# Performance work log

Measured on AMD Instinct MI355X. Metric: run time of the kernel, lower is better.

## Reference

```python
"""One inference step of a 4-layer hybrid causal decoder trunk, run for a prompt group and a sample group that share every parameter array.

Layer l (sandwich RMSNorm around every sub-layer; post-norm output added to the residual):
  x += 0.5 * post(SwiGLU_a(pre(x)))                          (macaron half-step FFN #1)
  even l: x += post(W_out[ B*conv3(C*h) | pool_mix(u) ])     (A short gated conv || B multi-scale pooling)
          with [h | C | B | u] = W_in pre(x)  (one combined input projection)
  odd  l: x += post(W_o SWA_GQA_sinks(pre(x)))               (C: sliding-window GQA, T5 relative bias, sinks)
  x += 0.5 * post(SwiGLU_b(pre(x)))                          (macaron half-step FFN #2)

Inputs:
  x_prompt   (BATCH, SEQ, D_MODEL)          positions 0..SEQ-1
  x_sample   (DEC_BATCH, DEC_SEQ, D_MODEL)  positions PAST_LEN..PAST_LEN+DEC_SEQ-1
  state_conv (N_EVEN, DEC_BATCH, CONV_K-1, D_CONV)       last 2 conv-input rows (C*h) per even layer
  state_pool (N_EVEN, DEC_BATCH, POOL_CTX, D_POOL)       last 15 pooling-input rows (u) per even layer
  cache_k    (N_ODD, DEC_BATCH, KV_BUF, N_KV_HEADS, HEAD_DIM)  last KV_BUF keys per odd layer
  cache_v    (N_ODD, DEC_BATCH, KV_BUF, N_KV_HEADS, HEAD_DIM)  last KV_BUF values per odd layer
  followed by the weights.

Returns (y_prompt, y_sample,
         conv_prompt (N_EVEN, BATCH, 2, D_CONV), pool_prompt (N_EVEN, BATCH, 15, D_POOL),
         k_prompt (N_ODD, BATCH, KV_BUF, N_KV_HEADS, HEAD_DIM), v_prompt (same),
         conv_sample (N_EVEN, DEC_BATCH, 2, D_CONV), pool_sample (N_EVEN, DEC_BATCH, 15, D_POOL),
         k_sample (N_ODD, DEC_BATCH, KV_BUF, N_KV_HEADS, HEAD_DIM), v_sample (same))
with y_prompt (BATCH, SEQ, D_MODEL) and y_sample (DEC_BATCH, DEC_SEQ, D_MODEL).
"""
import math
import jax, jax.numpy as jnp
from jax import lax

D_MODEL = 2048
BATCH = 4
SEQ = 2048
DEPTH = 4
DEC_BATCH = 32
DEC_SEQ = 8
PAST_LEN = 16384

N_EVEN = (DEPTH + 1) // 2
N_ODD = DEPTH // 2
D_FF = ((8 * D_MODEL // 3 + 127) // 128) * 128
D_CONV = D_MODEL // 2
CONV_K = 3
D_POOL = D_MODEL // 2
POOL_WINDOWS = (2, 4, 8, 16)
N_POOL_GROUPS = len(POOL_WINDOWS)
POOL_GW = D_POOL // N_POOL_GROUPS
POOL_CTX = max(POOL_WINDOWS) - 1
HEAD_DIM = 64
N_HEADS = D_MODEL // HEAD_DIM
N_KV_HEADS = N_HEADS // 8
GQ = N_HEADS // N_KV_HEADS
WINDOW = 128
BLOCK = WINDOW
KV_BUF = min(WINDOW, PAST_LEN)
ATTN_SCALE = HEAD_DIM ** -0.5
N_BUCKETS = 32
MAX_DISTANCE = 128
EPS = 1e-6
NEG = -1e30


def rms_norm(x, g):
    xf = x.astype(jnp.float32)
    y = xf * lax.rsqrt(jnp.mean(xf * xf, axis=-1, keepdims=True) + EPS)
    return (y * g.astype(jnp.float32)).astype(x.dtype)


def swiglu(x, w_in, w_out):
    gate, up = jnp.split(x @ w_in, 2, axis=-1)
    return (jax.nn.silu(gate) * up) @ w_out


def short_conv(v, ctx, w):
    L = v.shape[1]
    ext = jnp.concatenate([ctx.astype(v.dtype), v], axis=1)
    y = w[0] * ext[:, 0:L]
    for k in range(1, CONV_K):
        y = y + w[k] * ext[:, k:k + L]
    return y, ext[:, -(CONV_K - 1):]


def pool_mix(u, ctx, p0, w_grp, scale):
    N, L, _ = u.shape
    ext = jnp.concatenate([ctx.astype(u.dtype), u], axis=1)
    extf = ext.astype(jnp.float32)
    cs = jnp.concatenate([jnp.zeros((N, 1, D_POOL), jnp.float32), jnp.cumsum(extf, axis=1)], axis=1)
    end = cs[:, POOL_CTX + 1:POOL_CTX + 1 + L]
    pos = p0 + jnp.arange(L)
    uf = u.astype(jnp.float32)
    outs = []
    for gi, w in enumerate(POOL_WINDOWS):
        c0, c1 = gi * POOL_GW, (gi + 1) * POOL_GW
        start = cs[:, POOL_CTX + 1 - w:POOL_CTX + 1 - w + L, c0:c1]
        cnt = jnp.minimum(w, pos + 1).astype(jnp.float32)[None, :, None]
        outs.append((end[..., c0:c1] - start) / cnt - uf[..., c0:c1])
    d = jnp.stack(outs, axis=2).astype(u.dtype)
    y = jnp.einsum('nlgc,gcd->nlgd', d, w_grp).reshape(N, L, D_POOL)
    return y * scale, ext[:, -POOL_CTX:]


def t5_bucket(dist):
    max_exact = N_BUCKETS // 2
    n = jnp.maximum(dist, 0)
    ratio = jnp.log(jnp.maximum(n, 1).astype(jnp.float32) / max_exact) / math.log(MAX_DISTANCE / max_exact)
    large = jnp.minimum(max_exact + (ratio * (N_BUCKETS - max_exact)).astype(jnp.int32), N_BUCKETS - 1)
    return jnp.where(n < max_exact, n, large)


def sink_attend(q, k, v, dist, valid, sinks, rel_bias):
    Qn, Sn = dist.shape
    s = jnp.einsum('nbqkgd,nbskd->nbkgqs', q, k, preferred_element_type=jnp.float32) * ATTN_SCALE
    bias = rel_bias[t5_bucket(dist)].astype(jnp.float32)
    s = s + bias.transpose(2, 0, 1).reshape(N_KV_HEADS, GQ, Qn, Sn)
    s = jnp.where(valid[None, :, None, None], s, NEG)
    sink = sinks.astype(jnp.float32).reshape(N_KV_HEADS, GQ)[:, :, None, None]
    m = jnp.maximum(jnp.max(s, axis=-1, keepdims=True), sink)
    p = jnp.exp(s - m)
    p = p / (jnp.sum(p, axis=-1, keepdims=True) + jnp.exp(sink - m))
    return jnp.einsum('nbkgqs,nbskd->nbqkgd', p.astype(v.dtype), v)


def attn_prompt(q, k, v, sinks, rel_bias):
    N, L = q.shape[:2]
    nb = L // BLOCK
    qb = q.reshape(N, nb, BLOCK, N_KV_HEADS, GQ, HEAD_DIM)

    def band(t):
        tb = t.reshape(N, nb, BLOCK, N_KV_HEADS, HEAD_DIM)
        prev = jnp.concatenate([jnp.zeros_like(tb[:, :1]), tb[:, :-1]], axis=1)
        return jnp.concatenate([prev, tb], axis=2)

    qi = jnp.arange(BLOCK)[:, None]
    sj = jnp.arange(2 * BLOCK)[None, :]
    dist = BLOCK + qi - sj
    blk = jnp.arange(nb)[:, None, None]
    valid = (dist >= 0) & (dist <= WINDOW) & ((blk - 1) * BLOCK + sj >= 0)
    o = sink_attend(qb, band(k), band(v), dist, valid, sinks, rel_bias)
    return o.reshape(N, L, N_HEADS * HEAD_DIM)


def attn_sample(q, k, v, k_ctx, v_ctx, sinks, rel_bias):
    N, L = q.shape[:2]
    W = k_ctx.shape[1]
    kk = jnp.concatenate([k_ctx.astype(k.dtype), k], axis=1)
    vv = jnp.concatenate([v_ctx.astype(v.dtype), v], axis=1)
    qi = jnp.arange(L)[:, None]
    sj = jnp.arange(W + L)[None, :]
    dist = qi + W - sj
    valid = ((dist >= 0) & (dist <= WINDOW))[None]
    o = sink_attend(q.reshape(N, 1, L, N_KV_HEADS, GQ, HEAD_DIM), kk[:, None], vv[:, None],
                    dist, valid, sinks, rel_bias)
    return o.reshape(N, L, N_HEADS * HEAD_DIM), kk[:, -W:], vv[:, -W:]


def _trunk(x, conv_ctx, pool_ctx, k_ctx, v_ctx, p0, prompt, norm_g, w_ffn_in, w_ffn_out,
           w_mix_in, conv_w, pool_w, pool_scale, w_mix_out, w_qkv, w_o, attn_sinks, rel_bias):
    new_conv, new_pool, new_k, new_v = [], [], [], []
    for i in range(DEPTH):
        g = norm_g[i]
        x = x + 0.5 * rms_norm(swiglu(rms_norm(x, g[0]), w_ffn_in[i, 0], w_ffn_out[i, 0]), g[1])
        h = rms_norm(x, g[2])
        j = i // 2
        if i % 2 == 0:
            z = h @ w_mix_in[j]
            hc, gc, gb, u = jnp.split(z, [D_CONV, 2 * D_CONV, 3 * D_CONV], axis=-1)
            yc, cc = short_conv(gc * hc, conv_ctx[j], conv_w[j])
            yp, pc = pool_mix(u, pool_ctx[j], p0, pool_w[j], pool_scale[j])
            mix = jnp.concatenate([gb * yc, yp], axis=-1) @ w_mix_out[j]
            new_conv.append(cc)
            new_pool.append(pc)
        else:
            n, l = h.shape[:2]
            q, k, v = jnp.split(h @ w_qkv[j], [N_HEADS * HEAD_DIM, (N_HEADS + N_KV_HEADS) * HEAD_DIM], axis=-1)
            k = k.reshape(n, l, N_KV_HEADS, HEAD_DIM)
            v = v.reshape(n, l, N_KV_HEADS, HEAD_DIM)
            if prompt:
                att = attn_prompt(q, k, v, attn_sinks[j], rel_bias)
                kc, vc = k[:, -KV_BUF:], v[:, -KV_BUF:]
            else:
                att, kc, vc = attn_sample(q, k, v, k_ctx[j], v_ctx[j], attn_sinks[j], rel_bias)
            mix = att @ w_o[j]
            new_k.append(kc)
            new_v.append(vc)
        x = x + rms_norm(mix, g[3])
        x = x + 0.5 * rms_norm(swiglu(rms_norm(x, g[4]), w_ffn_in[i, 1], w_ffn_out[i, 1]), g[5])
    return x, jnp.stack(new_conv), jnp.stack(new_pool), jnp.stack(new_k), jnp.stack(new_v)


def setup_inputs(seed: int = 0) -> dict:
    key = jax.random.key(seed)
    ks = jax.random.split(key, 18)

    def nrm(k, shape, scale):
        return jax.random.normal(k, shape, jnp.float32) * scale

    return {
        "x_prompt": nrm(ks[0], (BATCH, SEQ, D_MODEL), 1.0),
        "x_sample": nrm(ks[1], (DEC_BATCH, DEC_SEQ, D_MODEL), 1.0),
        "state_conv": nrm(ks[2], (N_EVEN, DEC_BATCH, CONV_K - 1, D_CONV), 1.0),
        "state_pool": nrm(ks[3], (N_EVEN, DEC_BATCH, POOL_CTX, D_POOL), 1.0),
        "cache_k": nrm(ks[4], (N_ODD, DEC_BATCH, KV_BUF, N_KV_HEADS, HEAD_DIM), 1.0),
        "cache_v": nrm(ks[5], (N_ODD, DEC_BATCH, KV_BUF, N_KV_HEADS, HEAD_DIM), 1.0),
        "norm_g": 1.0 + nrm(ks[6], (DEPTH, 6, D_MODEL), 0.05),
        "w_ffn_in": nrm(ks[7], (DEPTH, 2, D_MODEL, 2 * D_FF), D_MODEL ** -0.5),
        "w_ffn_out": nrm(ks[8], (DEPTH, 2, D_FF, D_MODEL), D_FF ** -0.5),
        "w_mix_in": nrm(ks[9], (N_EVEN, D_MODEL, 3 * D_CONV + D_POOL), D_MODEL ** -0.5),
        "conv_w": nrm(ks[10], (N_EVEN, CONV_K, D_CONV), CONV_K ** -0.5),
        "pool_w": nrm(ks[11], (N_EVEN, N_POOL_GROUPS, POOL_GW, POOL_GW), POOL_GW ** -0.5),
        "pool_scale": 1.0 + nrm(ks[12], (N_EVEN, D_POOL), 0.1),
        "w_mix_out": nrm(ks[13], (N_EVEN, D_CONV + D_POOL, D_MODEL), (D_CONV + D_POOL) ** -0.5),
        "w_qkv": nrm(ks[14], (N_ODD, D_MODEL, (N_HEADS + 2 * N_KV_HEADS) * HEAD_DIM), D_MODEL ** -0.5),
        "w_o": nrm(ks[15], (N_ODD, N_HEADS * HEAD_DIM, D_MODEL), (N_HEADS * HEAD_DIM) ** -0.5),
        "attn_sinks": nrm(ks[16], (N_ODD, N_HEADS), 0.5),
        "rel_bias": nrm(ks[17], (N_BUCKETS, N_HEADS), 0.5),
    }


def reference(x_prompt, x_sample, state_conv, state_pool, cache_k, cache_v, norm_g, w_ffn_in,
              w_ffn_out, w_mix_in, conv_w, pool_w, pool_scale, w_mix_out, w_qkv, w_o,
              attn_sinks, rel_bias):
    nbp = x_prompt.shape[0]
    conv0 = jnp.zeros((N_EVEN, nbp, CONV_K - 1, D_CONV), x_prompt.dtype)
    pool0 = jnp.zeros((N_EVEN, nbp, POOL_CTX, D_POOL), x_prompt.dtype)
    y_prompt, conv_p, pool_p, k_p, v_p = _trunk(
        x_prompt, conv0, pool0, None, None, 0, True, norm_g, w_ffn_in, w_ffn_out,
        w_mix_in, conv_w, pool_w, pool_scale, w_mix_out, w_qkv, w_o, attn_sinks, rel_bias)
    y_sample, conv_s, pool_s, k_s, v_s = _trunk(
        x_sample, state_conv, state_pool, cache_k, cache_v, PAST_LEN, False, norm_g, w_ffn_in,
        w_ffn_out, w_mix_in, conv_w, pool_w, pool_scale, w_mix_out, w_qkv, w_o, attn_sinks, rel_bias)
    return (y_prompt, y_sample, conv_p, pool_p, k_p, v_p, conv_s, pool_s, k_s, v_s)
```

## Files before the change

kernel.hip:

```cpp
#include <hip/hip_runtime.h>
#include <cstdio>
#include <cstdint>

#define LAS __attribute__((address_space(3)))
#define GAS __attribute__((address_space(1)))

namespace pg8 {
typedef unsigned short bf16_t;
typedef short bf16x8 __attribute__((ext_vector_type(8)));
typedef float f32x4 __attribute__((ext_vector_type(4)));
typedef float f32x2 __attribute__((ext_vector_type(2)));
typedef unsigned u32x4 __attribute__((ext_vector_type(4)));
constexpr int BM = 256, BK = 64, HALF = 128, HTB = HALF * BK * 2, STAGE_BYTES = 8 * HTB, NXCD = 8, WGM = 8;

__host__ __device__ __forceinline__ int lds_byte(int r, int c) { const int st = (r >> 4) * 2 + (c >> 5), rr = r & 15, cc = c & 31, ob = rr * 64 + cc * 2; return st * 1024 + (ob ^ (((ob >> 9) & 1) << 5)); }
__host__ __device__ __forceinline__ void stage_rc(int b, int& R, int& C) { const int st = b / 1024, sb = b % 1024, swz = sb ^ (((sb >> 9) & 1) << 5); R = (st >> 1) * 16 + swz / 64; C = (st & 1) * 32 + (swz % 64) / 2; }
__host__ __device__ __forceinline__ int perm32(int rho) { const int n = rho >> 4, i = rho & 15; return 8 * (i >> 2) + 4 * n + (i & 3); }

struct Unit { int pm, pn; };
struct Gemm { const bf16_t* A; const bf16_t* Bt; int K, lda, ldb; size_t a_pm, a_pn, b_pn, b_pm; };
__device__ __forceinline__ Gemm plain_gemm(const bf16_t* A, const bf16_t* Bt, int K, int lda, int ldb) { return Gemm{A, Bt, K, lda, ldb, (size_t)BM * lda * 2, 0, (size_t)BM * ldb * 2, 0}; }

struct StaticOrder {
    int nM, nN, nwg, G, c;
// ... 161 lines not shown
#pragma unroll
                for (int m = 0; m < 4; ++m)
#pragma unroll
                    for (int n = 0; n < 2; ++n) acc[a][b][m][n] = (f32x4){0.f, 0.f, 0.f, 0.f};
        cur = nxt; cA = nA; cB = nB; ++ui;
        if constexpr (ALIGN_EPI) { if (wr == 1) PG8_BAR; }
    }
    PG8_WAIT_V(0);
    if constexpr (!ALIGN_EPI) { if (wr == 0) PG8_BAR; }
    PG8_BAR;
#undef PG8_SA
#undef PG8_SB
#undef PG8_STAGE
#undef PG8_LDA
#undef PG8_LDB
#undef PG8_MMA
#undef PG8_WAIT_V
#undef PG8_WAIT_L
#undef PG8_BAR
#undef PG8_SCHED
}
}

typedef unsigned short bf16;
typedef unsigned v4u __attribute__((ext_vector_type(4)));
typedef unsigned v2u __attribute__((ext_vector_type(2)));
typedef float f32x4 __attribute__((ext_vector_type(4)));
typedef float f32x2 __attribute__((ext_vector_type(2)));
typedef float f32x16 __attribute__((ext_vector_type(16)));
typedef short bf16x8 __attribute__((ext_vector_type(8)));
typedef short s16x4 __attribute__((ext_vector_type(4)));

constexpr int NWAVES = 8;
constexpr int D = 2048, MP = 8192, MS = 256, M = MP + MS, DFF = 5504, NFF = 2 * DFF, NMIX = 4096, NQKV = 2560, DCV = 1024;
constexpr int DFFP = 5632;
constexpr int NSL_FFN = DFFP / 256, NSL_MIX = D / 256;
constexpr int SEQ = 2048, NB = 4, DB = 32, DS = 8, NHEAD = 32, NKVH = 4, HD = 64, KVB = 128, PCTX = 15;
constexpr float EPS = 1e-6f;
constexpr float LOG2E = 1.4426950408889634f;

constexpr size_t O_Y = 0, O_CONVP = (size_t)M * D, O_POOLP = O_CONVP + 2 * NB * 2 * DCV, O_KP = O_POOLP + 2 * NB * PCTX * DCV, O_VP = O_KP + 2 * NB * KVB * 256,
                 O_CONVS = O_VP + 2 * NB * KVB * 256, O_POOLS = O_CONVS + 2 * DB * 2 * DCV, O_KS = O_POOLS + 2 * DB * PCTX * DCV, O_VS = O_KS + 2 * DB * KVB * 256, O_END = O_VS + 2 * DB * KVB * 256;
static_assert(O_END == 23273472, "output size");

constexpr size_t MiB = 1u << 20;
constexpr size_t WS_CTL = 0, CTL_ZERO_BYTES = 1 * MiB;
constexpr size_t WS_HB = 2 * MiB;
constexpr size_t WS_ACT = 36 * MiB;
constexpr size_t WS_Y = 128 * MiB;
constexpr size_t WS_Z = 194 * MiB;
constexpr size_t WS_CAT = 260 * MiB;
constexpr size_t WS_DP = 294 * MiB;
constexpr size_t WS_YP = 312 * MiB;
constexpr size_t WS_W = 360 * MiB;
constexpr size_t SZ_FFNIN = (size_t)NFF * D, SZ_FFNOUT = (size_t)D * DFFP, SZ_MIXIN = (size_t)NMIX * D, SZ_MIXOUT = (size_t)D * D, SZ_QKV = (size_t)NQKV * D, SZ_WO = (size_t)D * D, SZ_POOLW = 4 * 256 * 256;
constexpr size_t WO_FFNIN = 0, WO_FFNOUT = WO_FFNIN + 8 * SZ_FFNIN, WO_MIXIN = WO_FFNOUT + 8 * SZ_FFNOUT, WO_MIXOUT = WO_MIXIN + 2 * SZ_MIXIN, WO_QKV = WO_MIXOUT + 2 * SZ_MIXOUT,
                 WO_WO = WO_QKV + 2 * SZ_QKV, WO_POOLW = WO_WO + 2 * SZ_WO, WO_END = WO_POOLW + 2 * SZ_POOLW;
constexpr size_t WS_END = WS_W + WO_END * 2;
static_assert(WS_HB + (size_t)M * D * 2 <= WS_ACT && WS_ACT + (size_t)M * DFFP * 2 <= WS_Y && WS_Y + (size_t)M * D * 4 <= WS_Z && WS_Z + (size_t)M * NMIX * 2 <= WS_CAT && WS_CAT + (size_t)M * D * 2 <= WS_DP && WS_DP + (size_t)M * DCV * 2 <= WS_YP && WS_YP + (size_t)NSL_FFN * 256 * D * 4 <= WS_W, "ws map");
constexpr int CW_BAR = 4096;

constexpr int RING_BYTES = 135168;
constexpr int LDSCTL_OFF = RING_BYTES, MISC_OFF = LDSCTL_OFF + 320;
constexpr int LDS_BYTES = 147456;
static_assert(MISC_OFF + 128 <= LDS_BYTES, "LDS map");

// ... 62 lines not shown
            __builtin_amdgcn_fence(__ATOMIC_ACQUIRE, "agent");
            asm volatile("s_waitcnt vmcnt(0)" ::: "memory");
        }
    }
    __syncthreads();
}

__device__ __forceinline__ float wave_sum(float v) {
#pragma unroll
    for (int o = 1; o < 64; o <<= 1) v += __shfl_xor(v, o);
    return v;
}

__device__ __forceinline__ void tr_item(const float* __restrict__ src, int sld, bf16* __restrict__ dst, int K  , int k0, LAS float* scr, int lane) {
    const GAS float* s = (const GAS float*)src + (size_t)(k0 + (lane >> 4)) * sld + (lane & 15) * 4;
    f32x4 v[16];
#pragma unroll
    for (int it = 0; it < 16; ++it) v[it] = *(const GAS f32x4*)(s + (size_t)(4 * it) * sld);
#pragma unroll
    for (int it = 0; it < 16; ++it) { LAS float* w = scr + ((lane >> 4) + 4 * it) * 65 + (lane & 15) * 4; w[0] = v[it].x; w[1] = v[it].y; w[2] = v[it].z; w[3] = v[it].w; }
    LDS_WAIT(); asm volatile("" ::: "memory");
    const int c = lane >> 3, n1 = lane & 7;
#pragma unroll
    for (int jj = 0; jj < 8; ++jj) { const int n = n1 + 8 * jj; const LAS float* r = scr + (8 * c) * 65 + n;
        v4u o; o.x = pk2(r[0], r[65]); o.y = pk2(r[2 * 65], r[3 * 65]); o.z = pk2(r[4 * 65], r[5 * 65]); o.w = pk2(r[6 * 65], r[7 * 65]);
        *(GAS v4u*)(dst + (size_t)n * K + k0 + 8 * c) = o; }
    LDS_WAIT(); asm volatile("" ::: "memory");
}

struct Args { const float* in[18]; float* out; unsigned char* ws; };
typedef const __attribute__((address_space(4))) Args CArgs;
__device__ __forceinline__ CArgs* fresh_args() { CArgs* p = (CArgs*)__builtin_amdgcn_kernarg_segment_ptr(); asm volatile("" : "+s"(p)); return p; }

constexpr int IT_FFNIN = 8 * (D / 64) * (NFF / 64), IT_FFNOUT = 8 * (DFF / 64) * (D / 64), IT_MIXIN = 2 * (D / 64) * (NMIX / 64), IT_MIXOUT = 2 * (D / 64) * (D / 64),
              IT_QKV = 2 * (D / 64) * (NQKV / 64), IT_WO = IT_MIXOUT, IT_POOLW = 8 * 4 * 4;
constexpr int IT_TOTAL = IT_FFNIN + IT_FFNOUT + IT_MIXIN + IT_MIXOUT + IT_QKV + IT_WO + IT_POOLW;

__device__ __forceinline__ void prologue(CArgs* ap, LAS unsigned char* lds, int gw, int NGW, int wave, int lane) {
    struct { const float* in[18]; float* out; unsigned char* ws; } a;
    a.in[0] = ap->in[0]; a.in[1] = ap->in[1]; a.in[6] = ap->in[6]; a.in[7] = ap->in[7]; a.in[8] = ap->in[8]; a.in[9] = ap->in[9]; a.in[11] = ap->in[11]; a.in[13] = ap->in[13]; a.in[14] = ap->in[14]; a.in[15] = ap->in[15]; a.out = ap->out; a.ws = ap->ws;
    LAS float* scr = (LAS float*)(lds + wave * 16640);
    bf16* W = (bf16*)(a.ws + WS_W);
    for (int it = gw; it < IT_TOTAL; it += NGW) {
        int r = it;
        if (r < IT_FFNIN) { constexpr int per = (D / 64) * (NFF / 64), nbn = NFF / 64; const int mat = r / per, rr = r % per, kb = rr / nbn, nb = rr % nbn;
            const int n0 = nb * 64, tile = n0 >> 8, w = n0 & 255, scol = (w < 128) ? tile * 128 + w : DFF + tile * 128 + (w - 128);
            tr_item(a.in[7] + (size_t)mat * D * NFF + scol, NFF, W + WO_FFNIN + (size_t)mat * SZ_FFNIN + (size_t)n0 * D, D, kb * 64, scr, lane); continue; }
        r -= IT_FFNIN;
        if (r < IT_FFNOUT) { constexpr int per = (DFF / 64) * (D / 64), nbn = D / 64; const int mat = r / per, rr = r % per, kb = rr / nbn, nb = rr % nbn;
            tr_item(a.in[8] + (size_t)mat * DFF * D + nb * 64, D, W + WO_FFNOUT + (size_t)mat * SZ_FFNOUT + (size_t)(nb * 64) * DFFP, DFFP, kb * 64, scr, lane); continue; }
        r -= IT_FFNOUT;
        if (r < IT_MIXIN) { constexpr int per = (D / 64) * (NMIX / 64), nbn = NMIX / 64; const int mat = r / per, rr = r % per, kb = rr / nbn, nb = rr % nbn;
            tr_item(a.in[9] + (size_t)mat * D * NMIX + nb * 64, NMIX, W + WO_MIXIN + (size_t)mat * SZ_MIXIN + (size_t)(nb * 64) * D, D, kb * 64, scr, lane); continue; }
        r -= IT_MIXIN;
        if (r < IT_MIXOUT) { constexpr int per = (D / 64) * (D / 64), nbn = D / 64; const int mat = r / per, rr = r % per, kb = rr / nbn, nb = rr % nbn;
            tr_item(a.in[13] + (size_t)mat * D * D + nb * 64, D, W + WO_MIXOUT + (size_t)mat * SZ_MIXOUT + (size_t)(nb * 64) * D, D, kb * 64, scr, lane); continue; }
        r -= IT_MIXOUT;
        if (r < IT_QKV) { constexpr int per = (D / 64) * (NQKV / 64), nbn = NQKV / 64; const int mat = r / per, rr = r % per, kb = rr / nbn, nb = rr % nbn;
            tr_item(a.in[14] + (size_t)mat * D * NQKV + nb * 64, NQKV, W + WO_QKV + (size_t)mat * SZ_QKV + (size_t)(nb * 64) * D, D, kb * 64, scr, lane); continue; }
        r -= IT_QKV;
        if (r < IT_WO) { constexpr int per = (D / 64) * (D / 64), nbn = D / 64; const int mat = r / per, rr = r % per, kb = rr / nbn, nb = rr % nbn;
            tr_item(a.in[15] + (size_t)mat * D * D + nb * 64, D, W + WO_WO + (size_t)mat * SZ_WO + (size_t)(nb * 64) * D, D, kb * 64, scr, lane); continue; }
        r -= IT_WO;
        { const int mat = r >> 4, rr = r & 15, kb = rr >> 2, nb = rr & 3;
            tr_item(a.in[11] + (size_t)mat * 65536 + nb * 64, 256, W + WO_POOLW + (size_t)mat * 65536 + (size_t)(nb * 64) * 256, 256, kb * 64, scr, lane); }
    }
    for (int r = gw * 4 + (lane >> 4); r < 8 * D + M; r += NGW * 4) {
        bf16* p = r < 8 * D ? W + WO_FFNOUT + (size_t)r * DFFP + DFF : (bf16*)(a.ws + WS_ACT) + (size_t)(r - 8 * D) * DFFP + DFF;
        *(GAS v4u*)(p + (lane & 15) * 8) = (v4u){0u, 0u, 0u, 0u}; }
    const GAS f32x4* g4 = (const GAS f32x4*)a.in[6];
    for (int row = gw; row < M; row += NGW) {
        const float* xr = row < MP ? a.in[0] + (size_t)row * D : a.in[1] + (size_t)(row - MP) * D;
        const GAS f32x4* x4 = (const GAS f32x4*)xr + lane;
        f32x4 v[8]; float ss = 0.f;
#pragma unroll
        for (int j = 0; j < 8; ++j) { v[j] = x4[64 * j]; ss += (v[j].x * v[j].x + v[j].y * v[j].y) + (v[j].z * v[j].z + v[j].w * v[j].w); }
        const float rs = 1.0f / sqrtf(wave_sum(ss) * (1.f / D) + EPS);
        GAS f32x4* xo = (GAS f32x4*)(a.out + (size_t)row * D) + lane;
        GAS v2u* ho = (GAS v2u*)((bf16*)(a.ws + WS_HB) + (size_t)row * D) + lane;
#pragma unroll
        for (int j = 0; j < 8; ++j) { xo[64 * j] = v[j]; const f32x4 g = g4[lane + 64 * j];
            v2u o; o.x = pk2(v[j].x * rs * g.x, v[j].y * rs * g.y); o.y = pk2(v[j].z * rs * g.z, v[j].w * rs * g.w); ho[64 * j] = o; }
    }
}

__device__ __forceinline__ void norm_row(f32x4 (&y)[8], float* X, bf16* HB, float sc, const GAS f32x4* ga4, const GAS f32x4* gb4, int row, int lane) {
    GAS f32x4* x4 = (GAS f32x4*)(X + (size_t)row * D) + lane;
    f32x4 x[8]; float ss = 0.f;
#pragma unroll
    for (int j = 0; j < 8; ++j) x[j] = x4[64 * j];
#pragma unroll
    for (int j = 0; j < 8; ++j) ss += (y[j].x * y[j].x + y[j].y * y[j].y) + (y[j].z * y[j].z + y[j].w * y[j].w);
    const float r1 = sc / sqrtf(wave_sum(ss) * (1.f / D) + EPS);
    float s2 = 0.f;
#pragma unroll
    for (int j = 0; j < 8; ++j) { const f32x4 g = ga4[lane + 64 * j]; x[j] = x[j] + y[j] * g * r1; x4[64 * j] = x[j];
        s2 += (x[j].x * x[j].x + x[j].y * x[j].y) + (x[j].z * x[j].z + x[j].w * x[j].w); }
    if (gb4) {
        const float r2 = 1.0f / sqrtf(wave_sum(s2) * (1.f / D) + EPS);
        GAS v2u* ho = (GAS v2u*)(HB + (size_t)row * D) + lane;
#pragma unroll
        for (int j = 0; j < 8; ++j) { const f32x4 g = gb4[lane + 64 * j];
            v2u o; o.x = pk2(x[j].x * r2 * g.x, x[j].y * r2 * g.y); o.y = pk2(x[j].z * r2 * g.z, x[j].w * r2 * g.w); ho[64 * j] = o; }
    }
}
template <int NSL>
__device__ __forceinline__ void norm_phase(const float* Y, const float* YP, float* X, bf16* HB, float sc, const float* ga, const float* gb, int gw, int NGW, int lane) {
    const GAS f32x4* ga4 = (const GAS f32x4*)ga; const GAS f32x4* gb4 = (const GAS f32x4*)gb;
    if ((gw & 7) == 0) {
        for (int r = gw >> 3; r < MS; r += (NGW >> 3)) {
            const GAS f32x4* p4 = (const GAS f32x4*)(YP + (size_t)r * D) + lane;
            f32x4 y[8];
#pragma unroll
            for (int j = 0; j < 8; ++j) { f32x4 pv[NSL];
#pragma unroll
                for (int i = 0; i < NSL; ++i) pv[i] = p4[(size_t)i * (256 * D / 4) + 64 * j];
                f32x4 a = pv[0];
#pragma unroll
                for (int i = 1; i < NSL; ++i) a = a + pv[i];
                y[j] = a; }
            norm_row(y, X, HB, sc, ga4, gb4, MP + r, lane);
        }
    }
    for (int row = gw; row < MP; row += NGW) {
        const GAS f32x4* y4 = (const GAS f32x4*)(Y + (size_t)row * D) + lane;
        f32x4 y[8];
#pragma unroll
        for (int j = 0; j < 8; ++j) y[j] = y4[64 * j];
        norm_row(y, X, HB, sc, ga4, gb4, row, lane);
    }
}

__device__ __forceinline__ unsigned ldz(const bf16* Zb, unsigned off) { return *(const GAS unsigned*)((const GAS char*)Zb + off); }
__device__ __forceinline__ void convpool_phase(CArgs* ap, int j, int bid, int G, int tid) {
    const bf16* Z = (const bf16*)(ap->ws + WS_Z); bf16* CAT = (bf16*)(ap->ws + WS_CAT); bf16* DP = (bf16*)(ap->ws + WS_DP);
    const int c = 2 * tid, gi = tid >> 7, w = 2 << gi;
    const float* cw = ap->in[10] + (size_t)j * 3 * DCV + c;
    const f32x2 w0 = *(const f32x2*)cw, w1 = *(const f32x2*)(cw + DCV), w2 = *(const f32x2*)(cw + 2 * DCV);
    float* out = ap->out;
    for (int u = bid; u < 256 + DB; u += G) {
        if (u < 256) {
            const int b = u >> 6, t0 = (u & 63) * 32; const int rb = b * SEQ;
            const bf16* Zb = Z + (size_t)rb * NMIX; bf16* Cb = CAT + (size_t)rb * D; bf16* Db = DP + (size_t)rb * DCV;
            f32x2 vm2 = {0.f, 0.f}, vm1 = {0.f, 0.f}, S = {0.f, 0.f};
            if (t0 > 0) {
                { const unsigned o = (unsigned)((t0 - 2) * NMIX + c) * 2u; const unsigned h = ldz(Zb, o), g = ldz(Zb, o + 2048u); vm2 = (f32x2){bf_lo(h) * bf_lo(g), bf_hi(h) * bf_hi(g)}; }
                { const unsigned o = (unsigned)((t0 - 1) * NMIX + c) * 2u; const unsigned h = ldz(Zb, o), g = ldz(Zb, o + 2048u); vm1 = (f32x2){bf_lo(h) * bf_lo(g), bf_hi(h) * bf_hi(g)}; }
                for (int i = 1; i <= w; ++i) { const unsigned uu = ldz(Zb, (unsigned)((t0 - i) * NMIX + 3072 + c) * 2u); S.x += bf_lo(uu); S.y += bf_hi(uu); }
            }
            const bool lastc = (t0 == SEQ - 32);
#pragma unroll 2
            for (int t = t0; t < t0 + 32; ++t) {
                const unsigned o = (unsigned)(t * NMIX + c) * 2u;
                const unsigned hh = ldz(Zb, o), gg = ldz(Zb, o + 2048u), bb = ldz(Zb, o + 4096u), uu = ldz(Zb, o + 6144u);
                unsigned uo = 0u; if (t >= w) uo = ldz(Zb, (unsigned)((t - w) * NMIX + 3072 + c) * 2u);
                const f32x2 v = {bf_lo(hh) * bf_lo(gg), bf_hi(hh) * bf_hi(gg)};
                const f32x2 yc = w0 * vm2 + w1 * vm1 + w2 * v; vm2 = vm1; vm1 = v;
                const f32x2 ut = {bf_lo(uu), bf_hi(uu)};
                S.x += ut.x - bf_lo(uo); S.y += ut.y - bf_hi(uo);
                const float cnt = (float)((t + 1 < w) ? (t + 1) : w);
                const f32x2 dd = S / cnt - ut;
// ... 144 lines not shown
                      o0 = __builtin_amdgcn_mfma_f32_32x32x16_bf16(vf, pf, o0, 0, 0, 0); }
                    { const s16x4 lo = *(const LAS s16x4*)(vb + 32 * AT_VP), hh = *(const LAS s16x4*)(vb + 32 * AT_VP + 16); const bf16x8 vf = {lo[0], lo[1], lo[2], lo[3], hh[0], hh[1], hh[2], hh[3]};
                      o1 = __builtin_amdgcn_mfma_f32_32x32x16_bf16(vf, pf, o1, 0, 0, 0); }
                }
            }
            const float inv = 1.0f / ls;
            if (prompt || l31 < DS) {
                bf16* orow = ATT + (size_t)(prompt ? qrow : (row0 + l31)) * D + h * 64 + 4 * hi;
#pragma unroll
                for (int rq = 0; rq < 4; ++rq) {
                    v2u w0; w0.x = pk2(o0[4 * rq] * inv, o0[4 * rq + 1] * inv); w0.y = pk2(o0[4 * rq + 2] * inv, o0[4 * rq + 3] * inv); *(GAS v2u*)(orow + 8 * rq) = w0;
                    v2u w1; w1.x = pk2(o1[4 * rq] * inv, o1[4 * rq + 1] * inv); w1.y = pk2(o1[4 * rq + 2] * inv, o1[4 * rq + 3] * inv); *(GAS v2u*)(orow + 32 + 8 * rq) = w1;
                }
            }
        }
    }
    __syncthreads();
}

__global__ void __launch_bounds__(NWAVES * 64, 2) mega_fwd(Args args) {
    extern __shared__ __attribute__((aligned(16))) unsigned char lds_raw[];
    LAS unsigned char* lds = (LAS unsigned char*)lds_raw;
    const int tid = threadIdx.x, lane = tid & 63, wave = __builtin_amdgcn_readfirstlane(tid >> 6);
    const int G = gridDim.x, bid = blockIdx.x;
    const int vcu = (G % 8 == 0) ? (bid % 8) * (G / 8) + bid / 8 : bid;
    const int gw = vcu * NWAVES + wave, NGW = G * NWAVES;
    CArgs* ap0 = fresh_args();
    for (int u = tid; u < (LDS_BYTES - LDSCTL_OFF) / 4; u += NWAVES * 64) ((LAS unsigned*)(lds + LDSCTL_OFF))[u] = 0u;
    __syncthreads();
    XcdBarrier bar = xcd_barrier_post((unsigned*)(ap0->ws + WS_CTL) + CW_BAR, (volatile LAS unsigned*)(lds + MISC_OFF) + 8);
#define GRID_BAR() xcd_barrier(bar)
#define FRESH_TID() int tid_ = threadIdx.x; asm volatile("" : "+v"(tid_)); const int lane_ = tid_ & 63, wave_ = __builtin_amdgcn_readfirstlane(tid_ >> 6), gw_ = vcu * NWAVES + wave_; (void)lane_; (void)gw_

    prologue(ap0, lds, gw, NGW, wave, lane);
    GRID_BAR();

    for (int hl = 0; hl < 8; ++hl) {
        const int l = hl >> 1, f = hl & 1, j = l >> 1;
        const bool odd = (l & 1) != 0;
        {
            CArgs* ap = fresh_args(); unsigned char* ws = ap->ws;
            const pg8::Gemm g = pg8::plain_gemm((const bf16*)(ws + WS_HB), (const bf16*)(ws + WS_W) + WO_FFNIN + (size_t)hl * SZ_FFNIN, D, D, D); pg8::StaticOrder S; S.init(M, NFF, G, bid);
            pg8::EpiSwiGLU E{(bf16*)(ws + WS_ACT), DFFP};
            pg8::gemm_phase<pg8::EpiSwiGLU, pg8::StaticOrder, true, true>(lds, g, S, E);
        }
        GRID_BAR();
        {
            CArgs* ap = fresh_args(); unsigned char* ws = ap->ws;
            const bf16* Wo_ = (const bf16*)(ws + WS_W) + WO_FFNOUT + (size_t)hl * SZ_FFNOUT;
            { const pg8::Gemm g = pg8::plain_gemm((const bf16*)(ws + WS_ACT), Wo_, DFF, DFFP, DFFP); pg8::StaticOrder S; S.init(MP, D, G, bid);
              pg8::EpiF32 E{(float*)(ws + WS_Y), D};
              pg8::gemm_phase<pg8::EpiF32, pg8::StaticOrder, true, true>(lds, g, S, E); }
            { const pg8::Gemm g{(const bf16*)(ws + WS_ACT) + (size_t)MP * DFFP, Wo_, 256, DFFP, DFFP, 512, 0, (size_t)256 * DFFP * 2, 512}; pg8::StaticOrder S; S.init(NSL_FFN * 256, D, G, bid);
              pg8::EpiF32 E{(float*)(ws + WS_YP), D};
              pg8::gemm_phase<pg8::EpiF32, pg8::StaticOrder, true, true>(lds, g, S, E); }
        }
        GRID_BAR();
        {
            CArgs* ap = fresh_args(); unsigned char* ws = ap->ws; const float* NG = ap->in[6];
            const float* ga = NG + (size_t)(l * 6 + (f ? 5 : 1)) * D;
            const float* gb = f == 0 ? NG + (size_t)(l * 6 + 2) * D : (l < 3 ? NG + (size_t)((l + 1) * 6) * D : nullptr);
            FRESH_TID();
            norm_phase<NSL_FFN>((const float*)(ws + WS_Y), (const float*)(ws + WS_YP), ap->out, (bf16*)(ws + WS_HB), 0.5f, ga, gb, gw_, NGW, lane_);
        }
        GRID_BAR();
        if (f == 0) {
            {
                CArgs* ap = fresh_args(); unsigned char* ws = ap->ws;
                const int N = odd ? NQKV : NMIX; const bf16* W = (const bf16*)(ws + WS_W);
                const pg8::Gemm g = pg8::plain_gemm((const bf16*)(ws + WS_HB), odd ? W + WO_QKV + (size_t)j * SZ_QKV : W + WO_MIXIN + (size_t)j * SZ_MIXIN, D, D, D); pg8::StaticOrder S; S.init(M, N, G, bid);
                pg8::EpiBf16S E{(bf16*)(ws + WS_Z), N, nullptr, 0};
                pg8::gemm_phase<pg8::EpiBf16S, pg8::StaticOrder, true, true>(lds, g, S, E);
            }
            GRID_BAR();
            if (odd) {
                FRESH_TID();
                attention_phase(fresh_args(), lds, j, bid, G, tid_, wave_, lane_);
                GRID_BAR();
            } else {
                { FRESH_TID();
                  convpool_phase(fresh_args(), j, bid, G, tid_); }
                GRID_BAR();
                {
                    CArgs* ap = fresh_args(); unsigned char* ws = ap->ws;
                    const pg8::Gemm g{(const bf16*)(ws + WS_DP), (const bf16*)(ws + WS_W) + WO_POOLW + (size_t)j * SZ_POOLW, 256, DCV, 256, (size_t)256 * DCV * 2, 512, (size_t)256 * 256 * 2, 0}; pg8::StaticOrder S; S.init(M, DCV, G, bid);
                    pg8::EpiBf16S E{(bf16*)(ws + WS_CAT), D, ap->in[12] + (size_t)j * DCV, DCV};
                    pg8::gemm_phase<pg8::EpiBf16S, pg8::StaticOrder, true, true>(lds, g, S, E);
                }
                GRID_BAR();
            }
            {
                CArgs* ap = fresh_args(); unsigned char* ws = ap->ws; const bf16* W = (const bf16*)(ws + WS_W);
                const bf16* Wm = odd ? W + WO_WO + (size_t)j * SZ_WO : W + WO_MIXOUT + (size_t)j * SZ_MIXOUT;
                { const pg8::Gemm g = pg8::plain_gemm((const bf16*)(ws + WS_CAT), Wm, D, D, D); pg8::StaticOrder S; S.init(MP, D, G, bid);
                  pg8::EpiF32 E{(float*)(ws + WS_Y), D};
                  pg8::gemm_phase<pg8::EpiF32, pg8::StaticOrder, true, true>(lds, g, S, E); }
                { const pg8::Gemm g{(const bf16*)(ws + WS_CAT) + (size_t)MP * D, Wm, 256, D, D, 512, 0, (size_t)256 * D * 2, 512}; pg8::StaticOrder S; S.init(NSL_MIX * 256, D, G, bid);
                  pg8::EpiF32 E{(float*)(ws + WS_YP), D};
                  pg8::gemm_phase<pg8::EpiF32, pg8::StaticOrder, true, true>(lds, g, S, E); }
            }
            GRID_BAR();
            {   CArgs* ap = fresh_args(); unsigned char* ws = ap->ws; const float* NG = ap->in[6];
                FRESH_TID();
                norm_phase<NSL_MIX>((const float*)(ws + WS_Y), (const float*)(ws + WS_YP), ap->out, (bf16*)(ws + WS_HB), 1.0f, NG + (size_t)(l * 6 + 3) * D, NG + (size_t)(l * 6 + 4) * D, gw_, NGW, lane_); }
            GRID_BAR();
        }
    }
}

extern "C" void kernel_launch(void* const* d_in, const int* in_sizes, int n_in, void* d_out, int out_size, void* d_ws, size_t ws_size, hipStream_t stream) {
    static int grid = 0;
    if (grid == 0) {
        if (n_in != 18 || out_size != (int)O_END || ws_size < WS_END) { fprintf(stderr, "kernel_launch: unexpected shapes (n_in %d, out %d, ws %zu; need ws >= %zu)\n", n_in, out_size, ws_size, (size_t)WS_END); grid = -1; return; }
        int dev = 0, cus = 0, per_cu = 0;
        if (hipGetDevice(&dev) != hipSuccess || hipDeviceGetAttribute(&cus, hipDeviceAttributeMultiprocessorCount, dev) != hipSuccess) { grid = -1; return; }
        if (hipFuncSetAttribute((const void*)mega_fwd, hipFuncAttributeMaxDynamicSharedMemorySize, LDS_BYTES) != hipSuccess) { fprintf(stderr, "kernel_launch: hipFuncSetAttribute failed\n"); grid = -1; return; }
        if (hipOccupancyMaxActiveBlocksPerMultiprocessor(&per_cu, (const void*)mega_fwd, NWAVES * 64, LDS_BYTES) != hipSuccess || per_cu < 1)
            fprintf(stderr, "kernel_launch: occupancy query reports %d\n", per_cu);
        (void)hipGetLastError();
        grid = cus;
    }
    if (grid < 0) return;
    if (hipMemsetAsync((char*)d_ws + WS_CTL, 0, CTL_ZERO_BYTES, stream) != hipSuccess) return;
    Args a{};
    for (int i = 0; i < 18; ++i) a.in[i] = (const float*)d_in[i];
    a.out = (float*)d_out; a.ws = (unsigned char*)d_ws;
    hipLaunchKernelGGL(mega_fwd, dim3(grid), dim3(NWAVES * 64), LDS_BYTES, stream, a);
}
```

Baseline: 5.914 ms.

## Spread weight conversion across phases and store prompt GEMM outputs as bf16

```diff
diff --git a/kernel.hip b/kernel.hip
--- a/kernel.hip
+++ b/kernel.hip
@@ -217,6 +217,7 @@
 typedef short s16x4 __attribute__((ext_vector_type(4)));
 
 constexpr int NWAVES = 8;
+constexpr int CONV_PER_IDLE_WAVE = 6;
 constexpr int D = 2048, MP = 8192, MS = 256, M = MP + MS, DFF = 5504, NFF = 2 * DFF, NMIX = 4096, NQKV = 2560, DCV = 1024;
 constexpr int DFFP = 5632;
 constexpr int NSL_FFN = DFFP / 256, NSL_MIX = D / 256;
@@ -345,39 +346,51 @@
 typedef const __attribute__((address_space(4))) Args CArgs;
 __device__ __forceinline__ CArgs* fresh_args() { CArgs* p = (CArgs*)__builtin_amdgcn_kernarg_segment_ptr(); asm volatile("" : "+s"(p)); return p; }
 
-constexpr int IT_FFNIN = 8 * (D / 64) * (NFF / 64), IT_FFNOUT = 8 * (DFF / 64) * (D / 64), IT_MIXIN = 2 * (D / 64) * (NMIX / 64), IT_MIXOUT = 2 * (D / 64) * (D / 64),
-              IT_QKV = 2 * (D / 64) * (NQKV / 64), IT_WO = IT_MIXOUT, IT_POOLW = 8 * 4 * 4;
-constexpr int IT_TOTAL = IT_FFNIN + IT_FFNOUT + IT_MIXIN + IT_MIXOUT + IT_QKV + IT_WO + IT_POOLW;
+constexpr int CI_FFNIN = (D / 64) * (NFF / 64), CI_FFNOUT = (DFF / 64) * (D / 64), CI_MIXIN = (D / 64) * (NMIX / 64), CI_QKV = (D / 64) * (NQKV / 64), CI_SQ = (D / 64) * (D / 64), CI_POOLW = 4 * 16;
+constexpr int CI_EVEN = 2 * (CI_FFNIN + CI_FFNOUT) + CI_MIXIN + CI_POOLW + CI_SQ, CI_ODD = 2 * (CI_FFNIN + CI_FFNOUT) + CI_QKV + CI_SQ, CI_PAIR = CI_EVEN + CI_ODD, IT_TOTAL = 2 * CI_PAIR;
+__device__ __forceinline__ int conv_seg_start(int l, int seg) {
+    const int odd = l & 1; int o = (l >> 1) * CI_PAIR + (odd ? CI_EVEN : 0);
+    const int sz[7] = {CI_FFNIN, CI_FFNOUT, odd ? CI_QKV : CI_MIXIN, odd ? 0 : CI_POOLW, CI_SQ, CI_FFNIN, CI_FFNOUT};
+#pragma unroll
+    for (int i = 0; i < 7; ++i) o += (i < seg) ? sz[i] : 0;
+    return o;
+}
+__device__ __forceinline__ void conv_item(CArgs* ap, int it, LAS float* scr, int lane) {
+    bf16* W = (bf16*)(ap->ws + WS_W);
+    int l = 2 * (it / CI_PAIR), r = it % CI_PAIR; if (r >= CI_EVEN) { r -= CI_EVEN; l += 1; }
+    const int odd = l & 1, j = l >> 1;
+    int hl = 2 * l, kind;
+    if (r < CI_FFNIN) kind = 0;
+    else if ((r -= CI_FFNIN) < CI_FFNOUT) kind = 1;
+    else if ((r -= CI_FFNOUT) < (odd ? CI_QKV : CI_MIXIN)) kind = odd ? 3 : 2;
+    else if ((r -= (odd ? CI_QKV : CI_MIXIN)) < (odd ? 0 : CI_POOLW)) kind = 4;
+    else if ((r -= (odd ? 0 : CI_POOLW)) < CI_SQ) kind = odd ? 6 : 5;
+    else if ((r -= CI_SQ) < CI_FFNIN) { kind = 0; hl += 1; }
+    else { r -= CI_FFNIN; kind = 1; hl += 1; }
+    if (kind == 0) { constexpr int nbn = NFF / 64; const int kb = r / nbn, nb = r % nbn;
+        const int n0 = nb * 64, tile = n0 >> 8, w = n0 & 255, scol = (w < 128) ? tile * 128 + w : DFF + tile * 128 + (w - 128);
+        tr_item(ap->in[7] + (size_t)hl * D * NFF + scol, NFF, W + WO_FFNIN + (size_t)hl * SZ_FFNIN + (size_t)n0 * D, D, kb * 64, scr, lane); }
+    else if (kind == 1) { constexpr int nbn = D / 64; const int kb = r / nbn, nb = r % nbn;
+        tr_item(ap->in[8] + (size_t)hl * DFF * D + nb * 64, D, W + WO_FFNOUT + (size_t)hl * SZ_FFNOUT + (size_t)(nb * 64) * DFFP, DFFP, kb * 64, scr, lane); }
+    else if (kind == 2) { constexpr int nbn = NMIX / 64; const int kb = r / nbn, nb = r % nbn;
+        tr_item(ap->in[9] + (size_t)j * D * NMIX + nb * 64, NMIX, W + WO_MIXIN + (size_t)j * SZ_MIXIN + (size_t)(nb * 64) * D, D, kb * 64, scr, lane); }
+    else if (kind == 3) { constexpr int nbn = NQKV / 64; const int kb = r / nbn, nb = r % nbn;
+        tr_item(ap->in[14] + (size_t)j * D * NQKV + nb * 64, NQKV, W + WO_QKV + (size_t)j * SZ_QKV + (size_t)(nb * 64) * D, D, kb * 64, scr, lane); }
+    else if (kind == 4) { const int mat = j * 4 + (r >> 4), rr = r & 15, kb = rr >> 2, nb = rr & 3;
+        tr_item(ap->in[11] + (size_t)mat * 65536 + nb * 64, 256, W + WO_POOLW + (size_t)mat * 65536 + (size_t)(nb * 64) * 256, 256, kb * 64, scr, lane); }
+    else { constexpr int nbn = D / 64; const int kb = r / nbn, nb = r % nbn;
+        if (kind == 5) tr_item(ap->in[13] + (size_t)j * D * D + nb * 64, D, W + WO_MIXOUT + (size_t)j * SZ_MIXOUT + (size_t)(nb * 64) * D, D, kb * 64, scr, lane);
+        else tr_item(ap->in[15] + (size_t)j * D * D + nb * 64, D, W + WO_WO + (size_t)j * SZ_WO + (size_t)(nb * 64) * D, D, kb * 64, scr, lane); }
+}
+__device__ __forceinline__ void conv_range(CArgs* ap, LAS unsigned char* lds, int lo, int hi, int w, int nworkers, int wave, int lane) {
+    LAS float* scr = (LAS float*)(lds + wave * 16640);
+    for (int it = lo + w; it < hi; it += nworkers) conv_item(ap, it, scr, lane);
+}
 
 __device__ __forceinline__ void prologue(CArgs* ap, LAS unsigned char* lds, int gw, int NGW, int wave, int lane) {
     struct { const float* in[18]; float* out; unsigned char* ws; } a;
-    a.in[0] = ap->in[0]; a.in[1] = ap->in[1]; a.in[6] = ap->in[6]; a.in[7] = ap->in[7]; a.in[8] = ap->in[8]; a.in[9] = ap->in[9]; a.in[11] = ap->in[11]; a.in[13] = ap->in[13]; a.in[14] = ap->in[14]; a.in[15] = ap->in[15]; a.out = ap->out; a.ws = ap->ws;
-    LAS float* scr = (LAS float*)(lds + wave * 16640);
+    a.in[0] = ap->in[0]; a.in[1] = ap->in[1]; a.in[6] = ap->in[6]; a.out = ap->out; a.ws = ap->ws;
     bf16* W = (bf16*)(a.ws + WS_W);
-    for (int it = gw; it < IT_TOTAL; it += NGW) {
-        int r = it;
-        if (r < IT_FFNIN) { constexpr int per = (D / 64) * (NFF / 64), nbn = NFF / 64; const int mat = r / per, rr = r % per, kb = rr / nbn, nb = rr % nbn;
-            const int n0 = nb * 64, tile = n0 >> 8, w = n0 & 255, scol = (w < 128) ? tile * 128 + w : DFF + tile * 128 + (w - 128);
-            tr_item(a.in[7] + (size_t)mat * D * NFF + scol, NFF, W + WO_FFNIN + (size_t)mat * SZ_FFNIN + (size_t)n0 * D, D, kb * 64, scr, lane); continue; }
-        r -= IT_FFNIN;
-        if (r < IT_FFNOUT) { constexpr int per = (DFF / 64) * (D / 64), nbn = D / 64; const int mat = r / per, rr = r % per, kb = rr / nbn, nb = rr % nbn;
-            tr_item(a.in[8] + (size_t)mat * DFF * D + nb * 64, D, W + WO_FFNOUT + (size_t)mat * SZ_FFNOUT + (size_t)(nb * 64) * DFFP, DFFP, kb * 64, scr, lane); continue; }
-        r -= IT_FFNOUT;
-        if (r < IT_MIXIN) { constexpr int per = (D / 64) * (NMIX / 64), nbn = NMIX / 64; const int mat = r / per, rr = r % per, kb = rr / nbn, nb = rr % nbn;
-            tr_item(a.in[9] + (size_t)mat * D * NMIX + nb * 64, NMIX, W + WO_MIXIN + (size_t)mat * SZ_MIXIN + (size_t)(nb * 64) * D, D, kb * 64, scr, lane); continue; }
-        r -= IT_MIXIN;
-        if (r < IT_MIXOUT) { constexpr int per = (D / 64) * (D / 64), nbn = D / 64; const int mat = r / per, rr = r % per, kb = rr / nbn, nb = rr % nbn;
-            tr_item(a.in[13] + (size_t)mat * D * D + nb * 64, D, W + WO_MIXOUT + (size_t)mat * SZ_MIXOUT + (size_t)(nb * 64) * D, D, kb * 64, scr, lane); continue; }
-        r -= IT_MIXOUT;
-        if (r < IT_QKV) { constexpr int per = (D / 64) * (NQKV / 64), nbn = NQKV / 64; const int mat = r / per, rr = r % per, kb = rr / nbn, nb = rr % nbn;
-            tr_item(a.in[14] + (size_t)mat * D * NQKV + nb * 64, NQKV, W + WO_QKV + (size_t)mat * SZ_QKV + (size_t)(nb * 64) * D, D, kb * 64, scr, lane); continue; }
-        r -= IT_QKV;
-        if (r < IT_WO) { constexpr int per = (D / 64) * (D / 64), nbn = D / 64; const int mat = r / per, rr = r % per, kb = rr / nbn, nb = rr % nbn;
-            tr_item(a.in[15] + (size_t)mat * D * D + nb * 64, D, W + WO_WO + (size_t)mat * SZ_WO + (size_t)(nb * 64) * D, D, kb * 64, scr, lane); continue; }
-        r -= IT_WO;
-        { const int mat = r >> 4, rr = r & 15, kb = rr >> 2, nb = rr & 3;
-            tr_item(a.in[11] + (size_t)mat * 65536 + nb * 64, 256, W + WO_POOLW + (size_t)mat * 65536 + (size_t)(nb * 64) * 256, 256, kb * 64, scr, lane); }
-    }
     for (int r = gw * 4 + (lane >> 4); r < 8 * D + M; r += NGW * 4) {
         bf16* p = r < 8 * D ? W + WO_FFNOUT + (size_t)r * DFFP + DFF : (bf16*)(a.ws + WS_ACT) + (size_t)(r - 8 * D) * DFFP + DFF;
         *(GAS v4u*)(p + (lane & 15) * 8) = (v4u){0u, 0u, 0u, 0u}; }
@@ -418,7 +431,7 @@
     }
 }
 template <int NSL>
-__device__ __forceinline__ void norm_phase(const float* Y, const float* YP, float* X, bf16* HB, float sc, const float* ga, const float* gb, int gw, int NGW, int lane) {
+__device__ __forceinline__ void norm_phase(const bf16* Y, const float* YP, float* X, bf16* HB, float sc, const float* ga, const float* gb, int gw, int NGW, int lane) {
     const GAS f32x4* ga4 = (const GAS f32x4*)ga; const GAS f32x4* gb4 = (const GAS f32x4*)gb;
     if ((gw & 7) == 0) {
         for (int r = gw >> 3; r < MS; r += (NGW >> 3)) {
@@ -436,10 +449,10 @@
         }
     }
     for (int row = gw; row < MP; row += NGW) {
-        const GAS f32x4* y4 = (const GAS f32x4*)(Y + (size_t)row * D) + lane;
+        const GAS v2u* y2 = (const GAS v2u*)(Y + (size_t)row * D) + lane;
         f32x4 y[8];
 #pragma unroll
-        for (int j = 0; j < 8; ++j) y[j] = y4[64 * j];
+        for (int j = 0; j < 8; ++j) { const v2u w = y2[64 * j]; y[j] = (f32x4){bf_lo(w.x), bf_hi(w.x), bf_lo(w.y), bf_hi(w.y)}; }
         norm_row(y, X, HB, sc, ga4, gb4, row, lane);
     }
 }
@@ -650,7 +663,12 @@
 #define GRID_BAR() xcd_barrier(bar)
 #define FRESH_TID() int tid_ = threadIdx.x; asm volatile("" : "+v"(tid_)); const int lane_ = tid_ & 63, wave_ = __builtin_amdgcn_readfirstlane(tid_ >> 6), gw_ = vcu * NWAVES + wave_; (void)lane_; (void)gw_
 
+    int cursor = 0;
+#define ENSURE(need) do { const int need_ = (need); if (cursor < need_) { FRESH_TID(); conv_range(fresh_args(), lds, cursor, need_, gw_, NGW, wave_, lane_); cursor = need_; } } while (0)
+#define IDLE_CONV(first_idle) do { if (cursor < IT_TOTAL) { const int nid_ = G - (first_idle); int hi_ = cursor + nid_ * NWAVES * CONV_PER_IDLE_WAVE; if (hi_ > IT_TOTAL) hi_ = IT_TOTAL; \
+        if (bid >= (first_idle)) { FRESH_TID(); conv_range(fresh_args(), lds, cursor, hi_, (bid - (first_idle)) * NWAVES + wave_, nid_ * NWAVES, wave_, lane_); } cursor = hi_; } } while (0)
     prologue(ap0, lds, gw, NGW, wave, lane);
+    ENSURE(conv_seg_start(0, 1));
     GRID_BAR();
 
     for (int hl = 0; hl < 8; ++hl) {
@@ -662,13 +680,15 @@
             pg8::EpiSwiGLU E{(bf16*)(ws + WS_ACT), DFFP};
             pg8::gemm_phase<pg8::EpiSwiGLU, pg8::StaticOrder, true, true>(lds, g, S, E);
         }
+        IDLE_CONV((M / 256) * (NFF / 256) % 256);
+        ENSURE(conv_seg_start(l, f ? 7 : 2));
         GRID_BAR();
         {
             CArgs* ap = fresh_args(); unsigned char* ws = ap->ws;
             const bf16* Wo_ = (const bf16*)(ws + WS_W) + WO_FFNOUT + (size_t)hl * SZ_FFNOUT;
             { const pg8::Gemm g = pg8::plain_gemm((const bf16*)(ws + WS_ACT), Wo_, DFF, DFFP, DFFP); pg8::StaticOrder S; S.init(MP, D, G, bid);
-              pg8::EpiF32 E{(float*)(ws + WS_Y), D};
-              pg8::gemm_phase<pg8::EpiF32, pg8::StaticOrder, true, true>(lds, g, S, E); }
+              pg8::EpiBf16S E{(bf16*)(ws + WS_Y), D, nullptr, 0};
+              pg8::gemm_phase<pg8::EpiBf16S, pg8::StaticOrder, true, true>(lds, g, S, E); }
             { const pg8::Gemm g{(const bf16*)(ws + WS_ACT) + (size_t)MP * DFFP, Wo_, 256, DFFP, DFFP, 512, 0, (size_t)256 * DFFP * 2, 512}; pg8::StaticOrder S; S.init(NSL_FFN * 256, D, G, bid);
               pg8::EpiF32 E{(float*)(ws + WS_YP), D};
               pg8::gemm_phase<pg8::EpiF32, pg8::StaticOrder, true, true>(lds, g, S, E); }
@@ -679,8 +699,9 @@
             const float* ga = NG + (size_t)(l * 6 + (f ? 5 : 1)) * D;
             const float* gb = f == 0 ? NG + (size_t)(l * 6 + 2) * D : (l < 3 ? NG + (size_t)((l + 1) * 6) * D : nullptr);
             FRESH_TID();
-            norm_phase<NSL_FFN>((const float*)(ws + WS_Y), (const float*)(ws + WS_YP), ap->out, (bf16*)(ws + WS_HB), 0.5f, ga, gb, gw_, NGW, lane_);
-        }
+            norm_phase<NSL_FFN>((const bf16*)(ws + WS_Y), (const float*)(ws + WS_YP), ap->out, (bf16*)(ws + WS_HB), 0.5f, ga, gb, gw_, NGW, lane_);
+        }
+        ENSURE(f == 0 ? conv_seg_start(l, 3) : (l < 3 ? conv_seg_start(l + 1, 1) : IT_TOTAL));
         GRID_BAR();
         if (f == 0) {
             {
@@ -690,6 +711,8 @@
                 pg8::EpiBf16S E{(bf16*)(ws + WS_Z), N, nullptr, 0};
                 pg8::gemm_phase<pg8::EpiBf16S, pg8::StaticOrder, true, true>(lds, g, S, E);
             }
+            IDLE_CONV(odd ? (M / 256) * (NQKV / 256) % 256 : (M / 256) * (NMIX / 256) % 256);
+            ENSURE(conv_seg_start(l, 5));
             GRID_BAR();
             if (odd) {
                 FRESH_TID();
@@ -711,8 +734,8 @@
                 CArgs* ap = fresh_args(); unsigned char* ws = ap->ws; const bf16* W = (const bf16*)(ws + WS_W);
                 const bf16* Wm = odd ? W + WO_WO + (size_t)j * SZ_WO : W + WO_MIXOUT + (size_t)j * SZ_MIXOUT;
                 { const pg8::Gemm g = pg8::plain_gemm((const bf16*)(ws + WS_CAT), Wm, D, D, D); pg8::StaticOrder S; S.init(MP, D, G, bid);
-                  pg8::EpiF32 E{(float*)(ws + WS_Y), D};
-                  pg8::gemm_phase<pg8::EpiF32, pg8::StaticOrder, true, true>(lds, g, S, E); }
+                  pg8::EpiBf16S E{(bf16*)(ws + WS_Y), D, nullptr, 0};
+                  pg8::gemm_phase<pg8::EpiBf16S, pg8::StaticOrder, true, true>(lds, g, S, E); }
                 { const pg8::Gemm g{(const bf16*)(ws + WS_CAT) + (size_t)MP * D, Wm, 256, D, D, 512, 0, (size_t)256 * D * 2, 512}; pg8::StaticOrder S; S.init(NSL_MIX * 256, D, G, bid);
                   pg8::EpiF32 E{(float*)(ws + WS_YP), D};
                   pg8::gemm_phase<pg8::EpiF32, pg8::StaticOrder, true, true>(lds, g, S, E); }
@@ -720,7 +743,8 @@
             GRID_BAR();
             {   CArgs* ap = fresh_args(); unsigned char* ws = ap->ws; const float* NG = ap->in[6];
                 FRESH_TID();
-                norm_phase<NSL_MIX>((const float*)(ws + WS_Y), (const float*)(ws + WS_YP), ap->out, (bf16*)(ws + WS_HB), 1.0f, NG + (size_t)(l * 6 + 3) * D, NG + (size_t)(l * 6 + 4) * D, gw_, NGW, lane_); }
+                norm_phase<NSL_MIX>((const bf16*)(ws + WS_Y), (const float*)(ws + WS_YP), ap->out, (bf16*)(ws + WS_HB), 1.0f, NG + (size_t)(l * 6 + 3) * D, NG + (size_t)(l * 6 + 4) * D, gw_, NGW, lane_); }
+            ENSURE(conv_seg_start(l, 6));
             GRID_BAR();
         }
     }
```

Result: faster. 5.719 ms (-3.3%).
